# Kernel tuning notes

Hardware: AMD Instinct MI355X
Metric: run time of the kernel (lower is better)

Reference implementation:

```python
"""Hybrid streaming-encoder block (one trunk layer).

Hymba-style meta tokens are prepended, then each layer applies a pre-RMSNorm
parallel token-mixing sub-layer with two branches computed from one combined input
projection:
  A) differential attention (Diff-Transformer) with ALiBi and the block-causal chunk mask,
  B) forgetting attention (FoX) with per-head data-dependent forget gates and a per-frame causal mask.
Each branch is projected to D_MODEL, and the two are merged by per-channel sigmoid gates
computed from the normalised input (Griffin-style). One output projection and a residual add
follow. Next comes a pre-RMSNorm SwiGLU FFN with a residual add, then a final RMSNorm.
Meta tokens are dropped at the end.

Input  x: (BATCH, SEQ, D_MODEL) float32
Output  : (BATCH, SEQ, D_MODEL)
"""
import math
import jax, jax.numpy as jnp
from jax import lax
import numpy as np

D_MODEL = 2048
BATCH = 4
SEQ = 8192
DEPTH = 1

CHUNK = 64
N_META = 16
Q_BLOCK = 128
N_DIFF_HEADS = 4
DIFF_HEAD_DIM = 128
DIFF_WIDTH = N_DIFF_HEADS * 2 * DIFF_HEAD_DIM
N_FOX_HEADS = 8
FOX_HEAD_DIM = 128
FOX_WIDTH = N_FOX_HEADS * FOX_HEAD_DIM
D_FF = -(-8 * D_MODEL // (3 * 256)) * 256
RMS_EPS = 1e-6
SUBLN_EPS = 1e-5
SPLIT_SIZES = [DIFF_WIDTH, DIFF_WIDTH, DIFF_WIDTH, FOX_WIDTH, FOX_WIDTH, FOX_WIDTH,
               N_FOX_HEADS, D_MODEL, D_MODEL]
SPLIT_OFFSETS = np.cumsum(SPLIT_SIZES)[:-1].tolist()
N_IN_COLS = int(sum(SPLIT_SIZES))


def _rms_norm(x, g, eps):
    xf = x.astype(jnp.float32)
    y = xf * lax.rsqrt(jnp.mean(xf * xf, axis=-1, keepdims=True) + eps)
    return (y * g.astype(jnp.float32)).astype(x.dtype)


def _chunk_id(pos):
    return jnp.where(pos < N_META, 0, 1 + (pos - N_META) // CHUNK)


def _alibi_slopes(n):
    return jnp.asarray([2.0 ** (-8.0 * (i + 1) / n) for i in range(n)], dtype=jnp.float32)


def _diff_attention(q, k, v, lam, slopes, pos):
    b, l = q.shape[0], q.shape[1]
    n_blk = l // Q_BLOCK
    key_chunk = _chunk_id(pos)
    q_blk = jnp.moveaxis(q.reshape(b, n_blk, Q_BLOCK, N_DIFF_HEADS, 2, DIFF_HEAD_DIM), 1, 0)
    pos_blk = pos.reshape(n_blk, Q_BLOCK)
    scale = DIFF_HEAD_DIM ** -0.5

    def one_block(args):
        qi, pi = args
        s = jnp.einsum("bqhcd,bkhcd->bhcqk", qi, k).astype(jnp.float32) * scale
        dist = jnp.abs(pi[:, None] - pos[None, :]).astype(jnp.float32)
        s = s - slopes[:, None, None, None] * dist
        visible = key_chunk[None, :] <= _chunk_id(pi)[:, None]
        p = jax.nn.softmax(jnp.where(visible, s, -jnp.inf), axis=-1)
        w = p[:, :, 0] - lam * p[:, :, 1]
        return jnp.einsum("bhqk,bkhe->bqhe", w.astype(v.dtype), v)

    o = lax.map(one_block, (q_blk, pos_blk))
    return jnp.moveaxis(o, 0, 1).reshape(b, l, N_DIFF_HEADS, 2 * DIFF_HEAD_DIM)


def _forgetting_attention(q, k, v, log_f, pos):
    b, l = q.shape[0], q.shape[1]
    n_blk = l // Q_BLOCK
    cum = jnp.moveaxis(jnp.cumsum(log_f, axis=1), 2, 1)
    q_blk = jnp.moveaxis(q.reshape(b, n_blk, Q_BLOCK, N_FOX_HEADS, FOX_HEAD_DIM), 1, 0)
    c_blk = jnp.moveaxis(cum.reshape(b, N_FOX_HEADS, n_blk, Q_BLOCK), 2, 0)
    pos_blk = pos.reshape(n_blk, Q_BLOCK)
    scale = FOX_HEAD_DIM ** -0.5

    def one_block(args):
        qi, ci, pi = args
        s = (jnp.einsum("bqhd,bkhd->bhqk", qi, k).astype(jnp.float32) * scale
             + (ci[:, :, :, None] - cum[:, :, None, :]))
        visible = pos[None, :] <= pi[:, None]
        p = jax.nn.softmax(jnp.where(visible, s, -jnp.inf), axis=-1)
        return jnp.einsum("bhqk,bkhd->bqhd", p.astype(v.dtype), v)

    o = lax.map(one_block, (q_blk, c_blk, pos_blk))
    return jnp.moveaxis(o, 0, 1).reshape(b, l, N_FOX_HEADS * FOX_HEAD_DIM)


def _hybrid_layer(h, pos, slopes, lambda_init, g_mix, w_in, lambda_q1, lambda_k1, lambda_q2,
                  lambda_k2, g_subln, b_f, w_branch_a, w_branch_f, w_out, g_ffn, w_gate,
                  w_up, w_down):
    b, l, _ = h.shape
    u = _rms_norm(h, g_mix, RMS_EPS)
    z = u @ w_in
    qa, ka, va, qf, kf, vf, zf, za_gate, zf_gate = jnp.split(z, SPLIT_OFFSETS, axis=-1)

    lam = (jnp.exp(jnp.sum(lambda_q1.astype(jnp.float32) * lambda_k1.astype(jnp.float32)))
           - jnp.exp(jnp.sum(lambda_q2.astype(jnp.float32) * lambda_k2.astype(jnp.float32)))
           + lambda_init)
    oa = _diff_attention(qa.reshape(b, l, N_DIFF_HEADS, 2, DIFF_HEAD_DIM),
                         ka.reshape(b, l, N_DIFF_HEADS, 2, DIFF_HEAD_DIM),
                         va.reshape(b, l, N_DIFF_HEADS, 2 * DIFF_HEAD_DIM),
                         lam, slopes, pos)
    oa = (_rms_norm(oa, g_subln, SUBLN_EPS) * (1.0 - lambda_init)).reshape(b, l, DIFF_WIDTH)

    log_f = jax.nn.log_sigmoid(zf.astype(jnp.float32) + b_f.astype(jnp.float32))
    of = _forgetting_attention(qf.reshape(b, l, N_FOX_HEADS, FOX_HEAD_DIM),
                               kf.reshape(b, l, N_FOX_HEADS, FOX_HEAD_DIM),
                               vf.reshape(b, l, N_FOX_HEADS, FOX_HEAD_DIM),
                               log_f, pos)

    merged = jax.nn.sigmoid(za_gate) * (oa @ w_branch_a) + jax.nn.sigmoid(zf_gate) * (of @ w_branch_f)
    h = h + merged @ w_out

    v2 = _rms_norm(h, g_ffn, RMS_EPS)
    h = h + (jax.nn.silu(v2 @ w_gate) * (v2 @ w_up)) @ w_down
    return h


def setup_inputs(seed: int = 0) -> dict:
    key = jax.random.key(seed)
    ks = jax.random.split(key, 20)
    f32 = jnp.float32

    def nrm(k, shape, scale):
        return jax.random.normal(k, shape, f32) * scale

    return {
        "x": nrm(ks[0], (BATCH, SEQ, D_MODEL), 1.0),
        "meta": nrm(ks[1], (N_META, D_MODEL), 1.0),
        "g_mix": 1.0 + nrm(ks[2], (DEPTH, D_MODEL), 0.02),
        "w_in": nrm(ks[3], (DEPTH, D_MODEL, N_IN_COLS), D_MODEL ** -0.5),
        "lambda_q1": nrm(ks[4], (DEPTH, DIFF_HEAD_DIM), 0.1),
        "lambda_k1": nrm(ks[5], (DEPTH, DIFF_HEAD_DIM), 0.1),
        "lambda_q2": nrm(ks[6], (DEPTH, DIFF_HEAD_DIM), 0.1),
        "lambda_k2": nrm(ks[7], (DEPTH, DIFF_HEAD_DIM), 0.1),
        "g_subln": 1.0 + nrm(ks[8], (DEPTH, 2 * DIFF_HEAD_DIM), 0.02),
        "b_f": jax.random.uniform(ks[9], (DEPTH, N_FOX_HEADS), f32, 1.0, 4.0),
        "w_branch_a": nrm(ks[10], (DEPTH, DIFF_WIDTH, D_MODEL), DIFF_WIDTH ** -0.5),
        "w_branch_f": nrm(ks[11], (DEPTH, FOX_WIDTH, D_MODEL), FOX_WIDTH ** -0.5),
        "w_out": nrm(ks[12], (DEPTH, D_MODEL, D_MODEL), D_MODEL ** -0.5),
        "g_ffn": 1.0 + nrm(ks[13], (DEPTH, D_MODEL), 0.02),
        "w_gate": nrm(ks[14], (DEPTH, D_MODEL, D_FF), D_MODEL ** -0.5),
        "w_up": nrm(ks[15], (DEPTH, D_MODEL, D_FF), D_MODEL ** -0.5),
        "w_down": nrm(ks[16], (DEPTH, D_FF, D_MODEL), D_FF ** -0.5),
        "g_final": 1.0 + nrm(ks[17], (D_MODEL,), 0.02),
    }


def reference(x, meta, g_mix, w_in, lambda_q1, lambda_k1, lambda_q2, lambda_k2, g_subln, b_f,
              w_branch_a, w_branch_f, w_out, g_ffn, w_gate, w_up, w_down, g_final):
    b, s, _ = x.shape
    l_real = s + N_META
    l_pad = -(-l_real // Q_BLOCK) * Q_BLOCK
    h = jnp.concatenate([jnp.broadcast_to(meta[None].astype(x.dtype), (b, N_META, D_MODEL)), x], axis=1)
    h = jnp.pad(h, ((0, 0), (0, l_pad - l_real), (0, 0)))
    pos = jnp.arange(l_pad, dtype=jnp.int32)
    slopes = _alibi_slopes(N_DIFF_HEADS)
    for i in range(DEPTH):
        lambda_init = 0.8 - 0.6 * math.exp(-0.3 * i)
        h = _hybrid_layer(h, pos, slopes, lambda_init, g_mix[i], w_in[i], lambda_q1[i],
                          lambda_k1[i], lambda_q2[i], lambda_k2[i], g_subln[i], b_f[i],
                          w_branch_a[i], w_branch_f[i], w_out[i], g_ffn[i], w_gate[i],
                          w_up[i], w_down[i])
    h = _rms_norm(h, g_final, RMS_EPS)
    return h[:, N_META:N_META + s]
```

## Files before the change

kernel.hip:

```cpp
#include <hip/hip_runtime.h>
#include <hip/hip_cooperative_groups.h>
#include <cstdio>
#include <cstdint>
namespace cg = cooperative_groups;

#ifndef REP_PHASE
#define REP_PHASE -1
#endif
#ifndef ONE_LAUNCH
#define ONE_LAUNCH 1
#endif

typedef unsigned short bf16_t;
typedef short bf16x8 __attribute__((ext_vector_type(8)));
typedef short s16x4 __attribute__((ext_vector_type(4)));
typedef float f32x4 __attribute__((ext_vector_type(4)));
typedef float f32x16 __attribute__((ext_vector_type(16)));
typedef unsigned u32x4 __attribute__((ext_vector_type(4)));
typedef unsigned u32x2 __attribute__((ext_vector_type(2)));

constexpr int DM = 2048, NBATCH = 4, SEQ = 8192, NMETA = 16;
constexpr int VPAD = 48;
constexpr int LB = 8256;
constexpr int M = NBATCH * SEQ;
// ... 2 lines not shown
constexpr int N1 = 10240;
constexpr int DFF = 5632, N5 = 2 * DFF;
constexpr int NHD = 48;

constexpr size_t SZ_W1T = (size_t)N1 * DM * 2, SZ_WAT = (size_t)DM * 1024 * 2, SZ_WOT = (size_t)DM * DM * 2, SZ_W5T = (size_t)N5 * DM * 2, SZ_WDT = (size_t)DM * DFF * 2;
constexpr size_t WS_W1T = 0, WS_WAT = WS_W1T + SZ_W1T, WS_WFT = WS_WAT + SZ_WAT, WS_WOT = WS_WFT + SZ_WAT, WS_W5T = WS_WOT + SZ_WOT, WS_WDT = WS_W5T + SZ_W5T;
constexpr size_t WS_RA = WS_WDT + SZ_WDT;
constexpr size_t SZ_RA = (size_t)MQ * DM * 2;
constexpr size_t WS_RB = WS_RA + SZ_RA;
constexpr size_t SZ_RB = (size_t)NHD * MQ * 128 * 2;
constexpr size_t WS_RG = WS_RB + SZ_RB;
constexpr size_t SZ_RG = (size_t)M * 4096 * 2;
constexpr size_t WS_RSTD1 = WS_RG + SZ_RG, WS_SSQ2 = WS_RSTD1 + (size_t)MQ * 4, WS_SSQ3 = WS_SSQ2 + (size_t)M * 4;
constexpr size_t WS_LOGF = WS_SSQ3 + (size_t)M * 4, WS_CUM = WS_LOGF + (size_t)32 * LB * 4;
constexpr size_t WS_SCR = WS_CUM + (size_t)32 * LB * 4;
constexpr size_t WS_END = WS_SCR + (size_t)256 * 262144;
constexpr int LDS_BYTES = 131072;

namespace pg8 {
#define PG8_LAS __attribute__((address_space(3)))
constexpr int BM = 256, BK = 64, HALF = 128, HTB = HALF * BK * 2, STAGE_BYTES = 8 * HTB, NXCD = 8, WGM = 8;
__host__ __device__ __forceinline__ int lds_byte(int r, int c) { const int st = (r >> 4) * 2 + (c >> 5), rr = r & 15, cc = c & 31, ob = rr * 64 + cc * 2; return st * 1024 + (ob ^ (((ob >> 9) & 1) << 5)); }
__host__ __device__ __forceinline__ void stage_rc(int b, int& R, int& C) { const int st = b / 1024, sb = b % 1024, swz = sb ^ (((sb >> 9) & 1) << 5); R = (st >> 1) * 16 + swz / 64; C = (st & 1) * 32 + (swz % 64) / 2; }
__host__ __device__ __forceinline__ int perm32(int rho) { const int n = rho >> 4, i = rho & 15; return 8 * (i >> 2) + 4 * n + (i & 3); }
struct Unit { int pm, pn; };
struct Gemm { const bf16_t* A; const bf16_t* Bt; int M, N, K; };
struct StaticOrder {
    int nM, nN, nwg, G, c;
    __host__ __device__ void init(int M_, int N_, int G_, int c_) { nM = M_ / BM; nN = N_ / BM; nwg = nM * nN; G = G_; c = c_; }
    __host__ __device__ bool next(int i, Unit& u) const {
        const long L = (long)i * G + c; if (L >= nwg) return false;
// ... 108 lines not shown
__device__ __forceinline__ float bf2f(unsigned short b) { return __uint_as_float(((unsigned)b) << 16); }
__device__ __forceinline__ float sigmoidf_(float x) { return __builtin_amdgcn_rcpf(1.0f + __builtin_amdgcn_exp2f(-1.4426950408889634f * x)); }
__device__ __forceinline__ u32x4 pack8u(f32x4 a, f32x4 b) { u32x4 w = {pg8::cvt_pk_bf16(a[0], a[1]), pg8::cvt_pk_bf16(a[2], a[3]), pg8::cvt_pk_bf16(b[0], b[1]), pg8::cvt_pk_bf16(b[2], b[3])}; return w; }
__device__ __forceinline__ void unpack8(u32x4 w, f32x4& a, f32x4& b) {
    a = (f32x4){__uint_as_float(w.x << 16), __uint_as_float(w.x & 0xffff0000u), __uint_as_float(w.y << 16), __uint_as_float(w.y & 0xffff0000u)};
    b = (f32x4){__uint_as_float(w.z << 16), __uint_as_float(w.z & 0xffff0000u), __uint_as_float(w.w << 16), __uint_as_float(w.w & 0xffff0000u)};
}
__device__ __forceinline__ float wave_sum(float v) {
#pragma unroll
    for (int o = 32; o >= 1; o >>= 1) v += __shfl_xor(v, o);
    return v;
}

typedef f32x4 Acc[2][2][4][2];
struct Epi1 { static constexpr bool PERM = true;
    bf16_t* QKV; bf16_t* GATES; const float* rstd;
    __device__ __forceinline__ void operator()(const Acc& acc, const pg8::Unit& u, int wr, int wc, int fr, int fq) const {
        const int row0 = u.pm * 256 + wr * 64 + fr;
        if (u.pn < 24) {
#pragma unroll
            for (int ai = 0; ai < 2; ++ai)
#pragma unroll
                for (int m = 0; m < 4; ++m) { const int row = row0 + ai * 128 + m * 16; const float rs = rstd[row];
#pragma unroll
                    for (int bj = 0; bj < 2; ++bj) { bf16_t* dst = QKV + ((size_t)(2 * u.pn + bj) * MQ + row) * 128 + wc * 32 + 8 * fq;
                        *(u32x4*)dst = pack8u(acc[ai][bj][m][0] * rs, acc[ai][bj][m][1] * rs); } }
        } else {
            const int colb = (u.pn - 24) * 256 + wc * 32 + 8 * fq;
#pragma unroll
            for (int ai = 0; ai < 2; ++ai)
#pragma unroll
                for (int m = 0; m < 4; ++m) { const int row = row0 + ai * 128 + m * 16; const float rs = rstd[row];
#pragma unroll
                    for (int bj = 0; bj < 2; ++bj) { f32x4 v0 = acc[ai][bj][m][0] * rs, v1 = acc[ai][bj][m][1] * rs;
#pragma unroll
                        for (int j = 0; j < 4; ++j) { v0[j] = sigmoidf_(v0[j]); v1[j] = sigmoidf_(v1[j]); }
                        *(u32x4*)(GATES + (size_t)row * 4096 + colb + bj * 128) = pack8u(v0, v1); } }
        }
    }
};
struct Epi3a { static constexpr bool PERM = true;
// ... 90 lines not shown
__device__ __forceinline__ int crow(int r, int hi) { return (r & 3) + 8 * (r >> 2) + 4 * hi; }
__device__ __forceinline__ unsigned cvtpk(float lo, float hi) { unsigned r; asm volatile("v_cvt_pk_bf16_f32 %0, %1, %2" : "=v"(r) : "v"(lo), "v"(hi)); return r; }
__device__ __forceinline__ bf16x8 load8(const bf16_t* p) { return *reinterpret_cast<const bf16x8*>(p); }
__device__ __forceinline__ void mask_tile(f32x16& p0, f32x16& p1, int dqe, int dqt, unsigned W, float s2) {
    const float NEG = -__builtin_inff();
#pragma unroll
    for (int r = 0; r < 16; ++r) {
        const int c = (r & 3) + 8 * (r >> 2);
        const int a0 = c - dqt, a1 = c + 32 - dqt;
        p0[r] -= s2 * (float)(a0 > 0 ? a0 : 0);
        p1[r] -= s2 * (float)(a1 > 0 ? a1 : 0);
        if ((unsigned)(dqe - c) >= W) p0[r] = NEG;
        if ((unsigned)(dqe - c - 32) >= W) p1[r] = NEG;
    }
}
__device__ __forceinline__ void partialSM(f32x16& p0, f32x16& p1, float& m_reg, float& mn, float& alpha) {
    float pmax = p0[0]; for (int r = 1; r < 16; ++r) pmax = fmaxf(pmax, p0[r]); for (int r = 0; r < 16; ++r) pmax = fmaxf(pmax, p1[r]);
    { auto rr = __builtin_amdgcn_permlane32_swap(__float_as_uint(pmax), __float_as_uint(pmax), false, false);
      pmax = fmaxf(__uint_as_float(rr[0]), __uint_as_float(rr[1])); }
    constexpr float C2 = 1.4426950408889634f * SCALE;
    if (__builtin_expect(__all((pmax - m_reg) * SCALE <= THR), 1)) { mn = m_reg; alpha = 1.f; }
    else { mn = fmaxf(m_reg, pmax); alpha = __builtin_amdgcn_exp2f((m_reg - mn) * C2); m_reg = mn; }
    const float mnL = -mn * C2;
    for (int r = 0; r < 16; ++r) p0[r] = fmaf(p0[r], C2, mnL); for (int r = 0; r < 16; ++r) p1[r] = fmaf(p1[r], C2, mnL);
    for (int r = 0; r < 16; ++r) p0[r] = __builtin_amdgcn_exp2f(p0[r]);
}
__device__ __forceinline__ void finishSM(f32x16& p0, f32x16& p1, float alpha, float& l_reg, bf16x8& pa0, bf16x8& pa1, bf16x8& pa2, bf16x8& pa3) {
    for (int r = 0; r < 16; ++r) p1[r] = __builtin_amdgcn_exp2f(p1[r]);
    float ps = 0; for (int r = 0; r < 16; ++r) ps += p0[r]; for (int r = 0; r < 16; ++r) ps += p1[r];
    { auto rr = __builtin_amdgcn_permlane32_swap(__float_as_uint(ps), __float_as_uint(ps), false, false);
      ps = __uint_as_float(rr[0]) + __uint_as_float(rr[1]); }
    l_reg = l_reg * alpha + ps;
#define PK4(P, B_, OUT) do { unsigned a0 = cvtpk(P[B_+0], P[B_+1]), a1 = cvtpk(P[B_+2], P[B_+3]);                          \
        unsigned b0 = cvtpk(P[B_+4], P[B_+5]), b1 = cvtpk(P[B_+6], P[B_+7]);                                             \
        auto r0 = __builtin_amdgcn_permlane32_swap(a0, b0, false, false); auto r1 = __builtin_amdgcn_permlane32_swap(a1, b1, false, false); \
// ... 28 lines not shown
#undef PV_D0
#undef TRRD
}
struct Blk { const bf16_t* Q; const bf16_t* K; const bf16_t* V; const bf16_t* K0; const bf16_t* V0; bf16_t* O; int P0; int mode; float s2; };
struct Seam { bf16x8 qr[8]; bf16x8 st_v0, st_v1, st_k0, st_k1; };
#define ROW(p, k0, rr) ((p) + (size_t)((k0) + (rr)) * D + sc)
#define VMW() asm volatile("s_waitcnt vmcnt(0)" ::: "memory")
#define VMWN(n) asm volatile("s_waitcnt vmcnt(%0)" :: "i"(n) : "memory")
#define SLOAD_H(Kp, Vp, k0) do { S.st_v0 = load8(ROW(Vp, k0, sr)); S.st_v1 = load8(ROW(Vp, k0, 32 + sr));              \
                         S.st_k0 = load8(ROW(Kp, k0, sr)); S.st_k1 = load8(ROW(Kp, k0, 32 + sr)); } while (0)
#define SWRITE_HK(bf) do { *(bf16x8*)(K_lds + (bf) * SHM_K + kws) = S.st_k0; *(bf16x8*)(K_lds + (bf) * SHM_K + kws + 32 * 256) = S.st_k1; } while (0)
#define SWRITE_HV(bf) do { *(bf16x8*)(V_lds + (bf) * SHM_V + vst0) = S.st_v0; *(bf16x8*)(V_lds + (bf) * SHM_V + vst1) = S.st_v1; } while (0)
#define SWRITE_H(bf) do { SWRITE_HV(bf); SWRITE_HK(bf); } while (0)
__device__ __forceinline__ void attn_prime(const Blk& cur, char* lds, Seam& S, const int tid) {
    const int wid = __builtin_amdgcn_readfirstlane(tid >> 6), lane = tid & 63, r32 = lane & 31, hi = lane >> 5;
    const int sr = tid >> 4, sc = (tid & 15) * 8, kws = KSWZ(sr, sc * 2); char* K_lds = lds + 2 * SHM_V;
    for (int d0 = 0; d0 < 8; ++d0) S.qr[d0] = load8(cur.Q + (size_t)(wid * QBLK + r32) * D + d0 * 16 + hi * 8);
    SLOAD_H(cur.K0, cur.V0, 0); VMW(); SWRITE_HK(0);
    __syncthreads();
}
__device__ __forceinline__ void attn_block(const Blk& cur, const Blk& nxt, char* lds, Seam& S, float lam, float* scrT, float* scrD, const float* g_subln, const int tid) {
    const int wid = __builtin_amdgcn_readfirstlane(tid >> 6), lane = tid & 63, r32 = lane & 31, hi = lane >> 5;
    const int NT = (cur.P0 + QB - 1) / KVBLK + 1;
    const int qlo = cur.P0 + wid * QBLK;
    const int qt4 = qlo + r32 - 4 * hi;
    const bool isdiff = cur.mode != 0;
    char* V_lds = lds; char* K_lds = lds + 2 * SHM_V;
    float* ws = (float*)(lds + LDS_WS) + wid * 64; float* li_l = ws, * al_l = ws + 32;
    float m_reg = ((const float*)(lds + LDS_TAB))[qlo + r32] - 226.27417f, l_reg = 0; f32x16 o[4] = {};
    const int sr = tid >> 4, sc = (tid & 15) * 8, vst0 = v_st(sr, sc), vst1 = v_st(32 + sr, sc), kws = KSWZ(sr, sc * 2);
    const int vb0 = (int)(uintptr_t)V_lds + v_rd_base(lane);
    const bf16_t* Kh = cur.K; const bf16_t* Vh = cur.V;
#define RESC(a) do { if (__any((a) < 1.f)) { if (hi == 0) al_l[r32] = (a); asm volatile("s_waitcnt lgkmcnt(0)" ::: "memory");              \
                     for (int d_ = 0; d_ < 4; ++d_) for (int r = 0; r < 16; ++r) o[d_][r] *= al_l[crow(r, hi)]; } } while (0)
#define KBASE(t) ((t) * KVBLK)
#define BIAS(P0_, P1_, t) do { int h_ = hi; asm volatile("" : "+v"(h_)); const float* tb_ = (const float*)(lds + LDS_TAB) + (4 * h_ + KBASE(t));         \
        _Pragma("unroll") for (int i_ = 0; i_ < 4; ++i_) { const f32x4 b0_ = *(const f32x4*)(tb_ + 8 * i_), b1_ = *(const f32x4*)(tb_ + 32 + 8 * i_); \
            _Pragma("unroll") for (int j_ = 0; j_ < 4; ++j_) { P0_[4 * i_ + j_] += b0_[j_]; P1_[4 * i_ + j_] += b1_[j_]; } } } while (0)
#define MASKT(P0_, P1_, t) do { const int kb_ = KBASE(t); BIAS(P0_, P1_, t); if (kb_ + KVBLK - 1 > qlo || kb_ == 0) { int q_ = qt4; asm volatile("" : "+v"(q_)); const int qt_ = q_ + 4 * hi, qe_ = isdiff ? (qt_ | 63) : qt_;      \
            mask_tile(P0_, P1_, qe_ - kb_ - 4 * hi, q_ - kb_, (unsigned)(qe_ - 47), cur.s2); } } while (0)
#define SEAM_K0() do { VMWN(8); SWRITE_HK(0); SBAR(); } while (0)
    f32x16 pA0, pA1, pB0, pB1; float mnA, mnB, alA, alB; bf16x8 pa0, pa1, pa2, pa3;
    SWRITE_HV(0); SBAR();
    if (NT > 1) { SLOAD_H(Kh, Vh, KBASE(1)); }
    SBAR(); qkt<0>(pA0, pA1, K_lds, r32, hi, S.qr);
    MASKT(pA0, pA1, 0); partialSM(pA0, pA1, m_reg, mnA, alA);
    if (NT > 1) { VMW(); SWRITE_H(1); }
    __syncthreads();
#define HALF_STEP(PX0, PX1, mnX, alX, PY0, PY1, alY, t, KB, VB, SB_) do {                                                      \
        SBAR(); qkt<KB>(PX0, PX1, K_lds, r32, hi, S.qr);                                             \
        finishSM(PY0, PY1, alY, l_reg, pa0, pa1, pa2, pa3); SBAR();                                                           \
        if ((t) + 1 < NT) { SLOAD_H(Kh, Vh, KBASE((t) + 1)); SBAR(); }                                               \
        pv_tile<VB>(o, vb0, pa0, pa1, pa2, pa3); MASKT(PX0, PX1, (t)); partialSM(PX0, PX1, m_reg, mnX, alX);                                        \
        __syncthreads();                                                                                                      \
        if ((t) + 1 < NT) { VMW(); SWRITE_H(SB_); }                                                                          \
        RESC(alX); __syncthreads(); } while (0)
    for (int t = 1; t + 1 < NT; t += 2) {
        HALF_STEP(pB0, pB1, mnB, alB, pA0, pA1, alA, t, 1, 0, 0);
        HALF_STEP(pA0, pA1, mnA, alA, pB0, pB1, alB, t + 1, 0, 1, 1);
    }
    const bool even = (NT & 1) == 0;
    if (even) { SBAR(); qkt<1>(pB0, pB1, K_lds, r32, hi, S.qr); SBAR(); }
    { int t2 = tid; asm volatile("" : "+v"(t2));
      const int sr2 = t2 >> 4, sc2 = (t2 & 15) * 8, l2 = t2 & 63;
      const unsigned off = (unsigned)(sr2 * D + sc2);
      S.st_v0 = load8(nxt.V0 + off); S.st_v1 = load8(nxt.V0 + off + 32 * D); S.st_k0 = load8(nxt.K0 + off); S.st_k1 = load8(nxt.K0 + off + 32 * D); SBAR();
      const unsigned qoff = (unsigned)((wid * QBLK + (l2 & 31)) * D + (l2 >> 5) * 8);
#pragma unroll
      for (int d0 = 0; d0 < 8; ++d0) S.qr[d0] = load8(nxt.Q + qoff + d0 * 16); }
    SBAR();
    finishSM(pA0, pA1, alA, l_reg, pa0, pa1, pa2, pa3); SBAR();
    pv_tile<0>(o, vb0, pa0, pa1, pa2, pa3);
    if (even) { MASKT(pB0, pB1, NT - 1); partialSM(pB0, pB1, m_reg, mnB, alB); __syncthreads(); RESC(alB);
        finishSM(pB0, pB1, alB, l_reg, pa0, pa1, pa2, pa3); SBAR(); pv_tile<1>(o, vb0, pa0, pa1, pa2, pa3); }
    SBAR(); SEAM_K0();
    int ln = lane; asm volatile("" : "+v"(ln));
    const int r32e = ln & 31;
    if (hi == 0) li_l[r32] = l_reg; asm volatile("s_waitcnt lgkmcnt(0)" ::: "memory");
    float rli[16];
#pragma unroll
    for (int r = 0; r < 16; ++r) rli[r] = __builtin_amdgcn_rcpf(li_l[crow(r, hi)]);
    const int mode = cur.mode;
    if (mode == 0) {
        bf16_t* Ow = cur.O + (size_t)(wid * QBLK) * 1024;
#pragma unroll
        for (int r = 0; r < 16; ++r) { const int orow = crow(r, hi);
#pragma unroll
            for (int d0 = 0; d0 < 4; ++d0) { const float v = o[d0][r] * rli[r]; const float vn = __shfl_xor(v, 1);
                if ((r32e & 1) == 0) *(unsigned*)(Ow + (orow * 1024 + d0 * 32 + r32e)) = cvtpk(v, vn); } }
    } else if (mode == 1) {
// ... 76 lines not shown
        __syncthreads();
    }
}

__global__ void __launch_bounds__(512, 2) fwd_kernel(Params p) {
    extern __shared__ __attribute__((aligned(16))) unsigned char lds[];
    cg::grid_group grid = cg::this_grid();
    const int wid = __builtin_amdgcn_readfirstlane(threadIdx.x >> 6), G = gridDim.x, bx = blockIdx.x;
    unsigned char* ws = p.ws;
    bf16_t* W1T = (bf16_t*)(ws + WS_W1T); bf16_t* WAT = (bf16_t*)(ws + WS_WAT); bf16_t* WFT = (bf16_t*)(ws + WS_WFT); bf16_t* WOT = (bf16_t*)(ws + WS_WOT);
    bf16_t* W5T = (bf16_t*)(ws + WS_W5T); bf16_t* WDT = (bf16_t*)(ws + WS_WDT);
    bf16_t* XB = (bf16_t*)(ws + WS_RA); bf16_t* OA = (bf16_t*)(ws + WS_RA); bf16_t* OF = (bf16_t*)(ws + WS_RA + (size_t)M * 1024 * 2); bf16_t* H1B = (bf16_t*)(ws + WS_RA);
    bf16_t* QKV = (bf16_t*)(ws + WS_RB); float* TMP = (float*)(ws + WS_RB); bf16_t* MERGED = (bf16_t*)(ws + WS_RB + (size_t)M * DM * 4); bf16_t* ACT = (bf16_t*)(ws + WS_RB);
    bf16_t* GATES = (bf16_t*)(ws + WS_RG);
    float* RSTD1 = (float*)(ws + WS_RSTD1); float* SSQ2 = (float*)(ws + WS_SSQ2); float* SSQ3 = (float*)(ws + WS_SSQ3);
    float* LOGF = (float*)(ws + WS_LOGF); float* CUM = (float*)(ws + WS_CUM);
    const int lo = p.ph_lo, hi_ = p.ph_hi;
#define IN(k) (lo <= (k) && (k) < hi_)
#define SEAM(k) do { if (IN(k) && IN((k) + 1)) grid.sync(); } while (0)

    for (int rep_ = 0; rep_ < (REP_PHASE == 0 ? 2 : 1); ++rep_) if (IN(0)) {
        if (rep_) grid.sync();
        const int lane = fresh_lane(), tid = wid * 64 + lane;
        float* tile = (float*)lds;
        const float* w_in = p.in[3];
        transpose_job(w_in, NINC, 0, 96, DM, W1T, -1, p.in[2], tile, tid);
        transpose_job(w_in, NINC, 6152, 64, DM, W1T + (size_t)6144 * DM, -1, p.in[2], tile, tid);
        transpose_job(p.in[10], DM, 0, 32, 1024, WAT, -1, nullptr, tile, tid);
        transpose_job(p.in[11], DM, 0, 32, 1024, WFT, -1, nullptr, tile, tid);
        transpose_job(p.in[12], DM, 0, 32, DM, WOT, -1, nullptr, tile, tid);
        transpose_job(p.in[14], DFF, 0, 88, DM, W5T, 0, p.in[13], tile, tid);
// ... 23 lines not shown
            ss = wave_sum(ss);
#pragma unroll
            for (int j = 0; j < 8; ++j) zf[j] = wave_sum(zf[j]);
            const float rs = __builtin_amdgcn_rsqf(ss * (1.0f / 2048.0f) + 1e-6f);
            if (lane == 0) { RSTD1[row] = rs; if (!ismeta) { SSQ2[row] = 0.f; SSQ3[row] = 0.f; } }
            if (lane < 8) { float zz = zf[0];
#pragma unroll
                for (int j = 1; j < 8; ++j) zz = (lane == j) ? zf[j] : zz;
                const float y = zz * rs + b_f[lane];
                const float lf = fminf(y, 0.f) - log1pf(__expf(-fabsf(y)));
                if (!ismeta) { const int b = job >> 13, t = job & (SEQ - 1); LOGF[(size_t)(b * 8 + lane) * LB + 64 + t] = lf; }
                else { const int vp = VPAD + (job - M);
#pragma unroll
                    for (int b = 0; b < NBATCH; ++b) LOGF[(size_t)(b * 8 + lane) * LB + vp] = lf; } }
        }
        if (bx == 0) for (int i = tid; i < 32 * VPAD; i += 512) LOGF[(size_t)(i / VPAD) * LB + (i % VPAD)] = 0.f;
        __syncthreads();
    }
    SEAM(0);

    for (int rep_ = 0; rep_ < (REP_PHASE == 1 ? 2 : 1); ++rep_) if (IN(1)) {
        if (rep_) grid.sync();
        const int lane = fresh_lane(), tid = wid * 64 + lane;
        if (bx < 32) {
            const float* srcp = LOGF + (size_t)bx * LB; float* dstp = CUM + (size_t)bx * LB; float* red = (float*)lds;
            const int i0 = tid * 17; float vals[17]; float s = 0.f;
#pragma unroll
            for (int i = 0; i < 17; ++i) { const int k = i0 + i; vals[i] = k < LB ? srcp[k] : 0.f; s += vals[i]; vals[i] = s; }
            float incl = s;
#pragma unroll
// ... 13 lines not shown
                *(u32x4*)(QKV + ((size_t)hd * MQ + M + r) * 128 + ch * 8) = (u32x4){0u, 0u, 0u, 0u}; } }
            __syncthreads();
            for (int c0 = bx * 16; c0 < 4096; c0 += G * 16) {
#pragma unroll 1
                for (int cc = 0; cc < 2; ++cc) { const int c = c0 + wid * 2 + cc, sl = c >> 7, hd = sl < 16 ? 8 + sl : 16 + sl, n = hd * 128 + (c & 127);
                    f32x4 wa[8];
#pragma unroll
                    for (int q = 0; q < 4; ++q) unpack8(*(const u32x4*)(W1T + (size_t)n * DM + lane * 32 + q * 8), wa[2 * q], wa[2 * q + 1]);
                    float mine = 0.f;
#pragma unroll 1
                    for (int j = 0; j < 16; ++j) { float a = 0.f;
#pragma unroll
                        for (int q = 0; q < 4; ++q) { f32x4 x0, x1; unpack8(*(const u32x4*)(xm + (size_t)j * DM + lane * 32 + q * 8), x0, x1);
                            a += (x0[0] * wa[2 * q][0] + x0[1] * wa[2 * q][1]) + (x0[2] * wa[2 * q][2] + x0[3] * wa[2 * q][3]) + (x1[0] * wa[2 * q + 1][0] + x1[1] * wa[2 * q + 1][1]) + (x1[2] * wa[2 * q + 1][2] + x1[3] * wa[2 * q + 1][3]); }
                        a = wave_sum(a); mine = (lane == j) ? a : mine; }
                    if (lane < 16) { const float v = mine * RSTD1[M + VPAD + lane]; QKV[((size_t)hd * MQ + M + VPAD + lane) * 128 + (c & 127)] = (bf16_t)(pg8::cvt_pk_bf16(v, v) & 0xffffu); } }
            }
            __syncthreads();
        }
        pg8::Gemm g{XB, W1T, M, N1, DM}; pg8::StaticOrder S; S.init(M, N1, G, bx);
        Epi1 E{QKV, GATES, RSTD1};
        pg8::gemm_phase<Epi1, pg8::StaticOrder>((PG8_LAS unsigned char*)lds, g, S, E, wid * 64 + fresh_lane());
    }
    SEAM(1);

    for (int rep_ = 0; rep_ < (REP_PHASE == 2 ? 2 : 1); ++rep_) if (IN(2)) {
        if (rep_) grid.sync();
        const int lane = fresh_lane(), tid = wid * 64 + lane;
        float lam;
        { const float* q1 = p.in[4]; const float* k1 = p.in[5]; const float* q2 = p.in[6]; const float* k2 = p.in[7];
          float s1 = q1[lane] * k1[lane] + q1[lane + 64] * k1[lane + 64], s2 = q2[lane] * k2[lane] + q2[lane + 64] * k2[lane + 64];
          s1 = wave_sum(s1); s2 = wave_sum(s2); lam = __expf(s1) - __expf(s2) + 0.2f; lam = __uint_as_float(__builtin_amdgcn_readfirstlane(__float_as_uint(lam))); }
        const float* g_subln = p.in[8];
        float* scrT = (float*)(ws + WS_SCR + (size_t)bx * 262144); float* scrD = scrT + 32768;
        float* tabw = (float*)(lds + att::LDS_TAB);
        const int vcu = (G % 8 == 0) ? (bx % 8) * (G / 8) + bx / 8 : bx;
        const int nsi = (256 - vcu + G - 1) / G;
        const int nbp = nsi * 12;
        auto desc = [&](int bp) -> att::Blk {
            const int s = vcu + (bp / 12) * G, idx = bp % 12; att::Blk r;
            if (idx < 4) { const int pr = (s & ~31) * 2 + (s & 31) + 32 * (idx >> 1), bh = pr >> 4, y = pr & 15, qb = (idx & 1) ? 31 - y : y, b = bh >> 3, h = bh & 7;
                const size_t rb = (size_t)b * SEQ + 256 * qb; r.P0 = 64 + 256 * qb; r.mode = 0; r.s2 = 0.f;
                r.Q = QKV + ((size_t)(24 + h) * MQ + rb) * 128; r.K = QKV + ((size_t)(32 + h) * MQ + (size_t)b * SEQ) * 128 - 64 * 128; r.V = QKV + ((size_t)(40 + h) * MQ + (size_t)b * SEQ) * 128 - 64 * 128;
                r.K0 = QKV + ((size_t)(32 + h) * MQ + M) * 128; r.V0 = QKV + ((size_t)(40 + h) * MQ + M) * 128;
                r.O = OF + rb * 1024 + h * 128; }
            else { const int j = idx - 4, sel = j >> 2, pass = j & 3, e = pass >> 1, c = pass & 1, bh = s >> 4, y = s & 15, qb = sel ? 31 - y : y, b = bh >> 2, h = bh & 3;
                const size_t rb = (size_t)b * SEQ + 256 * qb; r.P0 = 64 + 256 * qb; r.mode = (c == 0) ? 1 : (e == 0 ? 2 : 3);
                r.s2 = 2.0f * 11.313708498984761f * (h == 0 ? 0.25f : h == 1 ? 0.0625f : h == 2 ? 0.015625f : 0.00390625f);
                r.Q = QKV + ((size_t)(2 * h + c) * MQ + rb) * 128; r.K = QKV + ((size_t)(8 + 2 * h + c) * MQ + (size_t)b * SEQ) * 128 - 64 * 128; r.V = QKV + ((size_t)(16 + 2 * h + e) * MQ + (size_t)b * SEQ) * 128 - 64 * 128;
                r.K0 = QKV + ((size_t)(8 + 2 * h + c) * MQ + M) * 128; r.V0 = QKV + ((size_t)(16 + 2 * h + e) * MQ + M) * 128;
                r.O = OA + rb * 1024 + h * 256; }
            return r; };
        if (nbp > 0) {
            att::Seam S;
            att::Blk cur = desc(0);
            att::attn_prime(cur, (char*)lds, S, wid * 64 + fresh_lane());
            for (int bp = 0; bp < nbp; ++bp) {
                const att::Blk nxt = desc(bp + 1 < nbp ? bp + 1 : bp);
                { const int s = vcu + (bp / 12) * G, idx = bp % 12; const int nk = cur.P0 + 256; const int tt = wid * 64 + fresh_lane();
                  if (idx < 4) { const int pr = (s & ~31) * 2 + (s & 31) + 32 * (idx >> 1), bh = pr >> 4; const float* cm = CUM + (size_t)bh * LB; const float cref = cm[cur.P0];
                      for (int k = tt; k < nk; k += 512) tabw[k] = cref - cm[k]; }
                  else { const float sl = 0.5f * cur.s2; for (int k = tt; k < nk; k += 512) tabw[k] = sl * (float)(k - cur.P0); } }
                __syncthreads();
                att::attn_block(cur, nxt, (char*)lds, S, lam, scrT, scrD, g_subln, wid * 64 + fresh_lane());
                cur = nxt;
            }
        }
        asm volatile("s_waitcnt vmcnt(0)" ::: "memory");
        __syncthreads();
    }
    SEAM(2);

    for (int rep_ = 0; rep_ < (REP_PHASE == 3 ? 2 : 1); ++rep_) if (IN(3)) {
        if (rep_) grid.sync();
        { pg8::Gemm g{OA, WAT, M, DM, 1024}; pg8::StaticOrder S; S.init(M, DM, G, bx); Epi3a E{TMP, GATES};
          pg8::gemm_phase<Epi3a, pg8::StaticOrder>((PG8_LAS unsigned char*)lds, g, S, E, wid * 64 + fresh_lane()); }
        { pg8::Gemm g{OF, WFT, M, DM, 1024}; pg8::StaticOrder S; S.init(M, DM, G, bx); Epi3b E{TMP, GATES, MERGED};
          pg8::gemm_phase<Epi3b, pg8::StaticOrder>((PG8_LAS unsigned char*)lds, g, S, E, wid * 64 + fresh_lane()); }
    }
    SEAM(3);
// ... 65 lines not shown
```

Measured before the change: 6.747 ms.

## Skip negligible KV tiles via norm bounds and use dynamic attention work queue

The QKV GEMM epilogue now accumulates per-row squared norms of the K heads into a new buffer. Before each attention block, the kernel bounds the maximum logit using the Q and K norms and binary-searches the bias table for the first KV tile that can still contribute. All earlier tiles are skipped, and PV/finish steps are also skipped when a whole tile underflows. Work is handed out through an atomic global counter in longest-first order instead of the static interleaving. The cost is atomics in the GEMM epilogue, extra reductions and syncs per block, and a tolerance-based skip that assumes the bias dominates the dot-product bound.

```diff
diff --git a/kernel.hip b/kernel.hip
--- a/kernel.hip
+++ b/kernel.hip
@@ -40,7 +40,9 @@
 constexpr size_t WS_RSTD1 = WS_RG + SZ_RG, WS_SSQ2 = WS_RSTD1 + (size_t)MQ * 4, WS_SSQ3 = WS_SSQ2 + (size_t)M * 4;
 constexpr size_t WS_LOGF = WS_SSQ3 + (size_t)M * 4, WS_CUM = WS_LOGF + (size_t)32 * LB * 4;
 constexpr size_t WS_SCR = WS_CUM + (size_t)32 * LB * 4;
-constexpr size_t WS_END = WS_SCR + (size_t)256 * 262144;
+constexpr size_t WS_KSQ = WS_SCR + (size_t)256 * 262144;
+constexpr size_t WS_QCTR = WS_KSQ + (size_t)16 * MQ * 4;
+constexpr size_t WS_END = WS_QCTR + 256;
 constexpr int LDS_BYTES = 131072;
 
 namespace pg8 {
@@ -179,17 +181,23 @@
 
 typedef f32x4 Acc[2][2][4][2];
 struct Epi1 { static constexpr bool PERM = true;
-    bf16_t* QKV; bf16_t* GATES; const float* rstd;
+    bf16_t* QKV; bf16_t* GATES; const float* rstd; float* KSQ;
     __device__ __forceinline__ void operator()(const Acc& acc, const pg8::Unit& u, int wr, int wc, int fr, int fq) const {
         const int row0 = u.pm * 256 + wr * 64 + fr;
         if (u.pn < 24) {
+            const bool iskh = (u.pn >= 4 && u.pn < 8) || (u.pn >= 16 && u.pn < 20);
+            const int ks0 = u.pn < 8 ? 2 * u.pn - 8 : 2 * u.pn - 32 + 8;
 #pragma unroll
             for (int ai = 0; ai < 2; ++ai)
 #pragma unroll
                 for (int m = 0; m < 4; ++m) { const int row = row0 + ai * 128 + m * 16; const float rs = rstd[row];
 #pragma unroll
                     for (int bj = 0; bj < 2; ++bj) { bf16_t* dst = QKV + ((size_t)(2 * u.pn + bj) * MQ + row) * 128 + wc * 32 + 8 * fq;
-                        *(u32x4*)dst = pack8u(acc[ai][bj][m][0] * rs, acc[ai][bj][m][1] * rs); } }
+                        const f32x4 v0 = acc[ai][bj][m][0] * rs, v1 = acc[ai][bj][m][1] * rs;
+                        *(u32x4*)dst = pack8u(v0, v1);
+                        if (iskh) { float ss = (v0[0] * v0[0] + v0[1] * v0[1]) + (v0[2] * v0[2] + v0[3] * v0[3]) + (v1[0] * v1[0] + v1[1] * v1[1]) + (v1[2] * v1[2] + v1[3] * v1[3]);
+                            ss += __shfl_xor(ss, 16); ss += __shfl_xor(ss, 32);
+                            if (fq == 0) unsafeAtomicAdd(KSQ + (size_t)(ks0 + bj) * MQ + row, ss); } } }
         } else {
             const int colb = (u.pn - 24) * 256 + wc * 32 + 8 * fq;
 #pragma unroll
@@ -310,11 +318,13 @@
         if ((unsigned)(dqe - c - 32) >= W) p1[r] = NEG;
     }
 }
-__device__ __forceinline__ void partialSM(f32x16& p0, f32x16& p1, float& m_reg, float& mn, float& alpha) {
+__device__ __forceinline__ void partialSM(f32x16& p0, f32x16& p1, float& m_reg, float& mn, float& alpha, bool& skip) {
     float pmax = p0[0]; for (int r = 1; r < 16; ++r) pmax = fmaxf(pmax, p0[r]); for (int r = 0; r < 16; ++r) pmax = fmaxf(pmax, p1[r]);
     { auto rr = __builtin_amdgcn_permlane32_swap(__float_as_uint(pmax), __float_as_uint(pmax), false, false);
       pmax = fmaxf(__uint_as_float(rr[0]), __uint_as_float(rr[1])); }
     constexpr float C2 = 1.4426950408889634f * SCALE;
+    skip = __all((pmax - m_reg) * C2 < -150.f);
+    if (skip) { mn = m_reg; alpha = 1.f; return; }
     if (__builtin_expect(__all((pmax - m_reg) * SCALE <= THR), 1)) { mn = m_reg; alpha = 1.f; }
     else { mn = fmaxf(m_reg, pmax); alpha = __builtin_amdgcn_exp2f((m_reg - mn) * C2); m_reg = mn; }
     const float mnL = -mn * C2;
@@ -373,14 +383,11 @@
 #define SWRITE_H(bf) do { SWRITE_HV(bf); SWRITE_HK(bf); } while (0)
 __device__ __forceinline__ void attn_prime(const Blk& cur, char* lds, Seam& S, const int tid) {
     const int wid = __builtin_amdgcn_readfirstlane(tid >> 6), lane = tid & 63, r32 = lane & 31, hi = lane >> 5;
-    const int sr = tid >> 4, sc = (tid & 15) * 8, kws = KSWZ(sr, sc * 2); char* K_lds = lds + 2 * SHM_V;
     for (int d0 = 0; d0 < 8; ++d0) S.qr[d0] = load8(cur.Q + (size_t)(wid * QBLK + r32) * D + d0 * 16 + hi * 8);
-    SLOAD_H(cur.K0, cur.V0, 0); VMW(); SWRITE_HK(0);
-    __syncthreads();
-}
-__device__ __forceinline__ void attn_block(const Blk& cur, const Blk& nxt, char* lds, Seam& S, float lam, float* scrT, float* scrD, const float* g_subln, const int tid) {
+}
+__device__ __forceinline__ void attn_block(const Blk& cur, const bf16_t* nxtQ, char* lds, Seam& S, float lam, float* scrT, float* scrD, const float* g_subln, const int tid, const int j_lo) {
     const int wid = __builtin_amdgcn_readfirstlane(tid >> 6), lane = tid & 63, r32 = lane & 31, hi = lane >> 5;
-    const int NT = (cur.P0 + QB - 1) / KVBLK + 1;
+    const int NT = (cur.P0 + QB - 1) / KVBLK + 1 - j_lo;
     const int qlo = cur.P0 + wid * QBLK;
     const int qt4 = qlo + r32 - 4 * hi;
     const bool isdiff = cur.mode != 0;
@@ -392,47 +399,47 @@
     const bf16_t* Kh = cur.K; const bf16_t* Vh = cur.V;
 #define RESC(a) do { if (__any((a) < 1.f)) { if (hi == 0) al_l[r32] = (a); asm volatile("s_waitcnt lgkmcnt(0)" ::: "memory");              \
                      for (int d_ = 0; d_ < 4; ++d_) for (int r = 0; r < 16; ++r) o[d_][r] *= al_l[crow(r, hi)]; } } while (0)
-#define KBASE(t) ((t) * KVBLK)
+#define KBASE(t) ((j_lo + (t)) * KVBLK)
 #define BIAS(P0_, P1_, t) do { int h_ = hi; asm volatile("" : "+v"(h_)); const float* tb_ = (const float*)(lds + LDS_TAB) + (4 * h_ + KBASE(t));         \
         _Pragma("unroll") for (int i_ = 0; i_ < 4; ++i_) { const f32x4 b0_ = *(const f32x4*)(tb_ + 8 * i_), b1_ = *(const f32x4*)(tb_ + 32 + 8 * i_); \
             _Pragma("unroll") for (int j_ = 0; j_ < 4; ++j_) { P0_[4 * i_ + j_] += b0_[j_]; P1_[4 * i_ + j_] += b1_[j_]; } } } while (0)
 #define MASKT(P0_, P1_, t) do { const int kb_ = KBASE(t); BIAS(P0_, P1_, t); if (kb_ + KVBLK - 1 > qlo || kb_ == 0) { int q_ = qt4; asm volatile("" : "+v"(q_)); const int qt_ = q_ + 4 * hi, qe_ = isdiff ? (qt_ | 63) : qt_;      \
             mask_tile(P0_, P1_, qe_ - kb_ - 4 * hi, q_ - kb_, (unsigned)(qe_ - 47), cur.s2); } } while (0)
 #define SEAM_K0() do { VMWN(8); SWRITE_HK(0); SBAR(); } while (0)
-    f32x16 pA0, pA1, pB0, pB1; float mnA, mnB, alA, alB; bf16x8 pa0, pa1, pa2, pa3;
-    SWRITE_HV(0); SBAR();
+    f32x16 pA0, pA1, pB0, pB1; float mnA, mnB, alA, alB; bf16x8 pa0, pa1, pa2, pa3; bool skA, skB;
+    { const bf16_t* kp = j_lo == 0 ? cur.K0 : Kh + (size_t)j_lo * KVBLK * D; const bf16_t* vp = j_lo == 0 ? cur.V0 : Vh + (size_t)j_lo * KVBLK * D;
+      SLOAD_H(kp, vp, 0); VMW(); SWRITE_H(0); SBAR(); }
     if (NT > 1) { SLOAD_H(Kh, Vh, KBASE(1)); }
+    __syncthreads();
     SBAR(); qkt<0>(pA0, pA1, K_lds, r32, hi, S.qr);
-    MASKT(pA0, pA1, 0); partialSM(pA0, pA1, m_reg, mnA, alA);
+    MASKT(pA0, pA1, 0); partialSM(pA0, pA1, m_reg, mnA, alA, skA);
     if (NT > 1) { VMW(); SWRITE_H(1); }
     __syncthreads();
-#define HALF_STEP(PX0, PX1, mnX, alX, PY0, PY1, alY, t, KB, VB, SB_) do {                                                      \
+#define HALF_STEP(PX0, PX1, mnX, alX, skX, PY0, PY1, alY, skY, t, KB, VB, SB_) do {                                                      \
         SBAR(); qkt<KB>(PX0, PX1, K_lds, r32, hi, S.qr);                                             \
-        finishSM(PY0, PY1, alY, l_reg, pa0, pa1, pa2, pa3); SBAR();                                                           \
+        if (!(skY)) finishSM(PY0, PY1, alY, l_reg, pa0, pa1, pa2, pa3); SBAR();                                               \
         if ((t) + 1 < NT) { SLOAD_H(Kh, Vh, KBASE((t) + 1)); SBAR(); }                                               \
-        pv_tile<VB>(o, vb0, pa0, pa1, pa2, pa3); MASKT(PX0, PX1, (t)); partialSM(PX0, PX1, m_reg, mnX, alX);                                        \
+        if (!(skY)) pv_tile<VB>(o, vb0, pa0, pa1, pa2, pa3); MASKT(PX0, PX1, (t)); partialSM(PX0, PX1, m_reg, mnX, alX, skX);                                        \
         __syncthreads();                                                                                                      \
         if ((t) + 1 < NT) { VMW(); SWRITE_H(SB_); }                                                                          \
         RESC(alX); __syncthreads(); } while (0)
     for (int t = 1; t + 1 < NT; t += 2) {
-        HALF_STEP(pB0, pB1, mnB, alB, pA0, pA1, alA, t, 1, 0, 0);
-        HALF_STEP(pA0, pA1, mnA, alA, pB0, pB1, alB, t + 1, 0, 1, 1);
+        HALF_STEP(pB0, pB1, mnB, alB, skB, pA0, pA1, alA, skA, t, 1, 0, 0);
+        HALF_STEP(pA0, pA1, mnA, alA, skA, pB0, pB1, alB, skB, t + 1, 0, 1, 1);
     }
     const bool even = (NT & 1) == 0;
     if (even) { SBAR(); qkt<1>(pB0, pB1, K_lds, r32, hi, S.qr); SBAR(); }
     { int t2 = tid; asm volatile("" : "+v"(t2));
-      const int sr2 = t2 >> 4, sc2 = (t2 & 15) * 8, l2 = t2 & 63;
-      const unsigned off = (unsigned)(sr2 * D + sc2);
-      S.st_v0 = load8(nxt.V0 + off); S.st_v1 = load8(nxt.V0 + off + 32 * D); S.st_k0 = load8(nxt.K0 + off); S.st_k1 = load8(nxt.K0 + off + 32 * D); SBAR();
+      const int l2 = t2 & 63;
       const unsigned qoff = (unsigned)((wid * QBLK + (l2 & 31)) * D + (l2 >> 5) * 8);
 #pragma unroll
-      for (int d0 = 0; d0 < 8; ++d0) S.qr[d0] = load8(nxt.Q + qoff + d0 * 16); }
+      for (int d0 = 0; d0 < 8; ++d0) S.qr[d0] = load8(nxtQ + qoff + d0 * 16); }
     SBAR();
-    finishSM(pA0, pA1, alA, l_reg, pa0, pa1, pa2, pa3); SBAR();
-    pv_tile<0>(o, vb0, pa0, pa1, pa2, pa3);
-    if (even) { MASKT(pB0, pB1, NT - 1); partialSM(pB0, pB1, m_reg, mnB, alB); __syncthreads(); RESC(alB);
-        finishSM(pB0, pB1, alB, l_reg, pa0, pa1, pa2, pa3); SBAR(); pv_tile<1>(o, vb0, pa0, pa1, pa2, pa3); }
-    SBAR(); SEAM_K0();
+    if (!skA) finishSM(pA0, pA1, alA, l_reg, pa0, pa1, pa2, pa3); SBAR();
+    if (!skA) pv_tile<0>(o, vb0, pa0, pa1, pa2, pa3);
+    if (even) { MASKT(pB0, pB1, NT - 1); partialSM(pB0, pB1, m_reg, mnB, alB, skB); __syncthreads(); RESC(alB);
+        if (!skB) { finishSM(pB0, pB1, alB, l_reg, pa0, pa1, pa2, pa3); SBAR(); pv_tile<1>(o, vb0, pa0, pa1, pa2, pa3); } }
+    SBAR();
     int ln = lane; asm volatile("" : "+v"(ln));
     const int r32e = ln & 31;
     if (hi == 0) li_l[r32] = l_reg; asm volatile("s_waitcnt lgkmcnt(0)" ::: "memory");
@@ -539,7 +546,7 @@
     bf16_t* QKV = (bf16_t*)(ws + WS_RB); float* TMP = (float*)(ws + WS_RB); bf16_t* MERGED = (bf16_t*)(ws + WS_RB + (size_t)M * DM * 4); bf16_t* ACT = (bf16_t*)(ws + WS_RB);
     bf16_t* GATES = (bf16_t*)(ws + WS_RG);
     float* RSTD1 = (float*)(ws + WS_RSTD1); float* SSQ2 = (float*)(ws + WS_SSQ2); float* SSQ3 = (float*)(ws + WS_SSQ3);
-    float* LOGF = (float*)(ws + WS_LOGF); float* CUM = (float*)(ws + WS_CUM);
+    float* LOGF = (float*)(ws + WS_LOGF); float* CUM = (float*)(ws + WS_CUM); float* KSQ = (float*)(ws + WS_KSQ);
     const int lo = p.ph_lo, hi_ = p.ph_hi;
 #define IN(k) (lo <= (k) && (k) < hi_)
 #define SEAM(k) do { if (IN(k) && IN((k) + 1)) grid.sync(); } while (0)
@@ -593,6 +600,8 @@
 #pragma unroll
                     for (int b = 0; b < NBATCH; ++b) LOGF[(size_t)(b * 8 + lane) * LB + vp] = lf; } }
         }
+        for (int i = bx * 512 + tid; i < 16 * MQ; i += G * 512) KSQ[i] = 0.f;
+        if (bx == 0 && tid == 0) *(unsigned*)(ws + WS_QCTR) = 0u;
         if (bx == 0) for (int i = tid; i < 32 * VPAD; i += 512) LOGF[(size_t)(i / VPAD) * LB + (i % VPAD)] = 0.f;
         __syncthreads();
     }
@@ -636,12 +645,13 @@
                         for (int q = 0; q < 4; ++q) { f32x4 x0, x1; unpack8(*(const u32x4*)(xm + (size_t)j * DM + lane * 32 + q * 8), x0, x1);
                             a += (x0[0] * wa[2 * q][0] + x0[1] * wa[2 * q][1]) + (x0[2] * wa[2 * q][2] + x0[3] * wa[2 * q][3]) + (x1[0] * wa[2 * q + 1][0] + x1[1] * wa[2 * q + 1][1]) + (x1[2] * wa[2 * q + 1][2] + x1[3] * wa[2 * q + 1][3]); }
                         a = wave_sum(a); mine = (lane == j) ? a : mine; }
-                    if (lane < 16) { const float v = mine * RSTD1[M + VPAD + lane]; QKV[((size_t)hd * MQ + M + VPAD + lane) * 128 + (c & 127)] = (bf16_t)(pg8::cvt_pk_bf16(v, v) & 0xffffu); } }
+                    if (lane < 16) { const float v = mine * RSTD1[M + VPAD + lane]; QKV[((size_t)hd * MQ + M + VPAD + lane) * 128 + (c & 127)] = (bf16_t)(pg8::cvt_pk_bf16(v, v) & 0xffffu);
+                        if (sl < 8 || (sl >= 16 && sl < 24)) unsafeAtomicAdd(KSQ + (size_t)(sl < 8 ? sl : sl - 8) * MQ + M + VPAD + lane, v * v); } }
             }
             __syncthreads();
         }
         pg8::Gemm g{XB, W1T, M, N1, DM}; pg8::StaticOrder S; S.init(M, N1, G, bx);
-        Epi1 E{QKV, GATES, RSTD1};
+        Epi1 E{QKV, GATES, RSTD1, KSQ};
         pg8::gemm_phase<Epi1, pg8::StaticOrder>((PG8_LAS unsigned char*)lds, g, S, E, wid * 64 + fresh_lane());
     }
     SEAM(1);
@@ -656,36 +666,62 @@
         const float* g_subln = p.in[8];
         float* scrT = (float*)(ws + WS_SCR + (size_t)bx * 262144); float* scrD = scrT + 32768;
         float* tabw = (float*)(lds + att::LDS_TAB);
-        const int vcu = (G % 8 == 0) ? (bx % 8) * (G / 8) + bx / 8 : bx;
-        const int nsi = (256 - vcu + G - 1) / G;
-        const int nbp = nsi * 12;
-        auto desc = [&](int bp) -> att::Blk {
-            const int s = vcu + (bp / 12) * G, idx = bp % 12; att::Blk r;
-            if (idx < 4) { const int pr = (s & ~31) * 2 + (s & 31) + 32 * (idx >> 1), bh = pr >> 4, y = pr & 15, qb = (idx & 1) ? 31 - y : y, b = bh >> 3, h = bh & 7;
+        constexpr int NITEM = 1536;
+        unsigned* qctr = (unsigned*)(ws + WS_QCTR);
+        float* red = (float*)(lds + att::LDS_TAB + 8256 * 4);
+        auto grab = [&]() -> int { if (wid == 0 && fresh_lane() == 0) red[16] = __uint_as_float(atomicAdd(qctr, 1u)); __syncthreads();
+                                   const int v = __builtin_amdgcn_readfirstlane((int)__float_as_uint(red[16])); __syncthreads(); return v; };
+        auto desc = [&](int item, int ps) -> att::Blk {
+            att::Blk r;
+            if (item >= 512) { const int j = item - 512, h = j >> 7, b = (j >> 5) & 3, qb = 31 - (j & 31);
                 const size_t rb = (size_t)b * SEQ + 256 * qb; r.P0 = 64 + 256 * qb; r.mode = 0; r.s2 = 0.f;
                 r.Q = QKV + ((size_t)(24 + h) * MQ + rb) * 128; r.K = QKV + ((size_t)(32 + h) * MQ + (size_t)b * SEQ) * 128 - 64 * 128; r.V = QKV + ((size_t)(40 + h) * MQ + (size_t)b * SEQ) * 128 - 64 * 128;
                 r.K0 = QKV + ((size_t)(32 + h) * MQ + M) * 128; r.V0 = QKV + ((size_t)(40 + h) * MQ + M) * 128;
                 r.O = OF + rb * 1024 + h * 128; }
-            else { const int j = idx - 4, sel = j >> 2, pass = j & 3, e = pass >> 1, c = pass & 1, bh = s >> 4, y = s & 15, qb = sel ? 31 - y : y, b = bh >> 2, h = bh & 3;
+            else { const int h = 3 - (item >> 7), b = (item >> 5) & 3, qb = 31 - (item & 31), e = ps >> 1, c = ps & 1;
                 const size_t rb = (size_t)b * SEQ + 256 * qb; r.P0 = 64 + 256 * qb; r.mode = (c == 0) ? 1 : (e == 0 ? 2 : 3);
                 r.s2 = 2.0f * 11.313708498984761f * (h == 0 ? 0.25f : h == 1 ? 0.0625f : h == 2 ? 0.015625f : 0.00390625f);
                 r.Q = QKV + ((size_t)(2 * h + c) * MQ + rb) * 128; r.K = QKV + ((size_t)(8 + 2 * h + c) * MQ + (size_t)b * SEQ) * 128 - 64 * 128; r.V = QKV + ((size_t)(16 + 2 * h + e) * MQ + (size_t)b * SEQ) * 128 - 64 * 128;
                 r.K0 = QKV + ((size_t)(8 + 2 * h + c) * MQ + M) * 128; r.V0 = QKV + ((size_t)(16 + 2 * h + e) * MQ + M) * 128;
                 r.O = OA + rb * 1024 + h * 256; }
             return r; };
-        if (nbp > 0) {
+        int item = grab();
+        if (item < NITEM) {
             att::Seam S;
-            att::Blk cur = desc(0);
-            att::attn_prime(cur, (char*)lds, S, wid * 64 + fresh_lane());
-            for (int bp = 0; bp < nbp; ++bp) {
-                const att::Blk nxt = desc(bp + 1 < nbp ? bp + 1 : bp);
-                { const int s = vcu + (bp / 12) * G, idx = bp % 12; const int nk = cur.P0 + 256; const int tt = wid * 64 + fresh_lane();
-                  if (idx < 4) { const int pr = (s & ~31) * 2 + (s & 31) + 32 * (idx >> 1), bh = pr >> 4; const float* cm = CUM + (size_t)bh * LB; const float cref = cm[cur.P0];
-                      for (int k = tt; k < nk; k += 512) tabw[k] = cref - cm[k]; }
-                  else { const float sl = 0.5f * cur.s2; for (int k = tt; k < nk; k += 512) tabw[k] = sl * (float)(k - cur.P0); } }
+            { const att::Blk first = desc(item, 0); att::attn_prime(first, (char*)lds, S, wid * 64 + fresh_lane()); }
+            while (item < NITEM) {
+              const int item_next = grab();
+              const int np = item < 512 ? 4 : 1;
+              for (int ps = 0; ps < np; ++ps) {
+                const att::Blk cur = desc(item, ps);
+                const bf16_t* nxtQ = (ps + 1 < np) ? desc(item, ps + 1).Q : (item_next < NITEM ? desc(item_next, 0).Q : cur.Q);
+                const int tt = wid * 64 + fresh_lane(), ln_ = tt & 63;
+                float km = 0.f;
+                { const int nk = cur.P0 + 256;
+                  if (item >= 512) { const int j = item - 512, h = j >> 7, b = (j >> 5) & 3; const float* cm = CUM + (size_t)(b * 8 + h) * LB; const float cref = cm[cur.P0];
+                      const float* kq = KSQ + (size_t)(8 + h) * MQ;
+                      for (int k = tt; k < nk; k += 512) { tabw[k] = cref - cm[k]; km = fmaxf(km, kq[k < 64 ? M + k : b * SEQ + k - 64]); } }
+                  else { const int h = 3 - (item >> 7), b = (item >> 5) & 3, c = ps & 1; const float sl = 0.5f * cur.s2; const float* kq = KSQ + (size_t)(2 * h + c) * MQ;
+                      for (int k = tt; k < nk; k += 512) { tabw[k] = sl * (float)(k - cur.P0); km = fmaxf(km, kq[k < 64 ? M + k : b * SEQ + k - 64]); } } }
+                float qs = 0.f;
+#pragma unroll
+                for (int d0 = 0; d0 < 8; ++d0) { f32x4 a, b2; unpack8(*reinterpret_cast<const u32x4*>(&S.qr[d0]), a, b2); qs += (a[0] * a[0] + a[1] * a[1]) + (a[2] * a[2] + a[3] * a[3]) + (b2[0] * b2[0] + b2[1] * b2[1]) + (b2[2] * b2[2] + b2[3] * b2[3]); }
+                qs += __shfl_xor(qs, 32);
+#pragma unroll
+                for (int o = 32; o >= 1; o >>= 1) { qs = fmaxf(qs, __shfl_xor(qs, o)); km = fmaxf(km, __shfl_xor(km, o)); }
+                if (ln_ == 0) { red[wid] = qs; red[8 + wid] = km; }
                 __syncthreads();
-                att::attn_block(cur, nxt, (char*)lds, S, lam, scrT, scrD, g_subln, wid * 64 + fresh_lane());
-                cur = nxt;
+                int j_lo;
+                { float q2 = red[0], k2 = red[8];
+#pragma unroll
+                  for (int w = 1; w < 8; ++w) { q2 = fmaxf(q2, red[w]); k2 = fmaxf(k2, red[8 + w]); }
+                  const float Bnd = sqrtf(q2 * k2) * 1.05f + 1.0f; const float thr = -(1176.3f + 226.3f + Bnd);
+                  int lo_ = 0, hi_2 = (cur.P0 + 255) / 64;
+                  while (lo_ < hi_2) { const int mid = (lo_ + hi_2) >> 1; if (tabw[64 * mid + 63] < thr) lo_ = mid + 1; else hi_2 = mid; }
+                  j_lo = __builtin_amdgcn_readfirstlane(lo_); }
+                att::attn_block(cur, nxtQ, (char*)lds, S, lam, scrT, scrD, g_subln, wid * 64 + fresh_lane(), j_lo);
+              }
+              item = item_next;
             }
         }
         asm volatile("s_waitcnt vmcnt(0)" ::: "memory");
```

Result: faster. 6.288 ms (-6.8%).
